# Performance work log

Hardware: AMD Instinct MI355X
Metric: run time of the kernel (lower is better)

Reference implementation:

```python
"""Hybrid bidirectional encoder trunk (Hymba-style parallel head groups).

Each layer: RMSNorm -> one combined input projection whose columns are split among
  A) chunked gMLP spatial gating (6 heads x 128 ch, 128-position chunks, full 128x128 W_s),
  B) FNet Fourier mixing (4 groups x 128 ch, Re of orthonormal 2-D DFT over (positions, group channels)),
  C) bidirectional S5 diagonal SSM (48 groups x 16 ch, 64 complex states per group, ZOH,
     associative scan each direction, Re(C h) + D u, then GELU + sigmoid GLU),
per-mixer output RMSNorm, concat -> one output projection -> residual; then RMSNorm -> SwiGLU FFN -> residual.
Final RMSNorm. Two request batches share all weights.
Inputs: x_prompt (BATCH, SEQ, D_MODEL), x_sample (DEC_BATCH, DEC_SEQ, D_MODEL).
Outputs: (y_prompt (BATCH, SEQ, D_MODEL), y_sample (DEC_BATCH, DEC_SEQ, D_MODEL)).
"""
import math
import jax, jax.numpy as jnp
from jax import lax

D_MODEL = 2048
BATCH = 4
SEQ = 4096
DEPTH = 2
DEC_BATCH = 2
DEC_SEQ = 4096

MIX_WIDTH = D_MODEL
A_HEADS = 6
A_HEAD_DIM = 128
A_WIDTH = A_HEADS * A_HEAD_DIM
CHUNK = 128
B_HEADS = 4
B_HEAD_DIM = 128
B_WIDTH = B_HEADS * B_HEAD_DIM
C_WIDTH = MIX_WIDTH - A_WIDTH - B_WIDTH
C_GROUP = 16
C_GROUPS = C_WIDTH // C_GROUP
C_STATE = 64
IN_WIDTH = 2 * A_WIDTH + B_WIDTH + C_WIDTH
D_FF = -(-8 * D_MODEL // (3 * 256)) * 256
EPS = 1e-6


def rms_norm(x, g):
    xf = x.astype(jnp.float32)
    y = xf * lax.rsqrt(jnp.mean(xf * xf, axis=-1, keepdims=True) + EPS)
    return (y * g.astype(jnp.float32)).astype(x.dtype)


def gmlp_mixer(z, v_gain, w_s, b_s):
    nb, s, _ = z.shape
    z = jax.nn.gelu(z)
    u, v = jnp.split(z, 2, axis=-1)
    v = rms_norm(v.reshape(nb, s, A_HEADS, A_HEAD_DIM), v_gain.reshape(A_HEADS, A_HEAD_DIM))
    vc = v.reshape(nb, s // CHUNK, CHUNK, A_HEADS, A_HEAD_DIM)
    mixed = jnp.einsum('hqk,bnkhd->bnqhd', w_s, vc) + b_s.T[None, None, :, :, None]
    return u * mixed.reshape(nb, s, A_WIDTH)


def fourier_mixer(z):
    nb, s, _ = z.shape
    zh = z.reshape(nb, s, B_HEADS, B_HEAD_DIM).astype(jnp.float32)
    f = jnp.fft.fft2(zh, axes=(1, 3), norm='ortho').real
    return f.reshape(nb, s, B_WIDTH).astype(z.dtype)


def _complex_diag_scan(a_re, a_im, x_re, x_im, reverse):
    def combine(e1, e2):
        a1r, a1i, x1r, x1i = e1
        a2r, a2i, x2r, x2i = e2
        return (a2r * a1r - a2i * a1i,
                a2r * a1i + a2i * a1r,
                a2r * x1r - a2i * x1i + x2r,
                a2r * x1i + a2i * x1r + x2i)
    ar = jnp.broadcast_to(a_re, x_re.shape)
    ai = jnp.broadcast_to(a_im, x_re.shape)
    _, _, hr, hi = lax.associative_scan(combine, (ar, ai, x_re, x_im), axis=1, reverse=reverse)
    return hr, hi


def s5_mixer(z, lam_re, lam_im, log_step, b_re, b_im, c_re, c_im, d_skip, w_glu, b_glu):
    nb, s, _ = z.shape
    f32 = jnp.float32
    u = z.reshape(nb, s, C_GROUPS, C_GROUP).astype(f32)
    lr = lam_re.astype(f32)
    li = lam_im.astype(f32)
    step = jnp.exp(log_step.astype(f32))[..., None]
    mag = jnp.exp(lr * step)
    ab_re = mag * jnp.cos(li * step)
    ab_im = mag * jnp.sin(li * step)
    den = lr * lr + li * li
    nr = ab_re - 1.0
    q_re = (nr * lr + ab_im * li) / den
    q_im = (ab_im * lr - nr * li) / den
    br = b_re.astype(f32)[None]
    bi = b_im.astype(f32)[None]
    bb_re = q_re[..., None] * br - q_im[..., None] * bi
    bb_im = q_re[..., None] * bi + q_im[..., None] * br
    h_re = 0.0
    h_im = 0.0
    for t, rev in ((0, False), (1, True)):
        xr = jnp.einsum('bsgc,gpc->bsgp', u, bb_re[t])
        xi = jnp.einsum('bsgc,gpc->bsgp', u, bb_im[t])
        hr, hi = _complex_diag_scan(ab_re[t], ab_im[t], xr, xi, rev)
        h_re = h_re + hr
        h_im = h_im + hi
    y = (jnp.einsum('bsgp,gcp->bsgc', h_re, c_re.astype(f32))
         - jnp.einsum('bsgp,gcp->bsgc', h_im, c_im.astype(f32))
         + d_skip.astype(f32).reshape(C_GROUPS, C_GROUP) * u)
    y = jax.nn.gelu(y.reshape(nb, s, C_WIDTH)).astype(z.dtype)
    return y * jax.nn.sigmoid(y @ w_glu + b_glu)


def trunk(x, p):
    for l in range(DEPTH):
        h = rms_norm(x, p['norm1_g'][l])
        zin = h @ p['w_in'][l]
        za = zin[..., :2 * A_WIDTH]
        zb = zin[..., 2 * A_WIDTH:2 * A_WIDTH + B_WIDTH]
        zc = zin[..., 2 * A_WIDTH + B_WIDTH:]
        ya = gmlp_mixer(za, p['a_v_g'][l], p['a_ws'][l], p['a_bs'][l])
        yb = fourier_mixer(zb)
        yc = s5_mixer(zc, p['c_lam_re'][l], p['c_lam_im'][l], p['c_log_step'][l],
                      p['c_b_re'][l], p['c_b_im'][l], p['c_c_re'][l], p['c_c_im'][l],
                      p['c_d'][l], p['c_w_glu'][l], p['c_b_glu'][l])
        og = p['out_norm_g'][l]
        y = jnp.concatenate([
            rms_norm(ya, og[:A_WIDTH]),
            rms_norm(yb, og[A_WIDTH:A_WIDTH + B_WIDTH]),
            rms_norm(yc, og[A_WIDTH + B_WIDTH:])], axis=-1)
        x = x + y @ p['w_out'][l]
        h = rms_norm(x, p['norm2_g'][l])
        x = x + (jax.nn.silu(h @ p['w_gate'][l]) * (h @ p['w_up'][l])) @ p['w_down'][l]
    return rms_norm(x, p['final_g'])


def setup_inputs(seed: int = 0) -> dict:
    key = jax.random.key(seed)
    k = jax.random.split(key, 24)
    f32 = jnp.float32
    nrm = lambda kk, shape, scale: jax.random.normal(kk, shape, f32) * scale
    n_idx = jnp.arange(C_STATE, dtype=f32)
    return {
        'x_prompt': nrm(k[0], (BATCH, SEQ, D_MODEL), 1.0),
        'x_sample': nrm(k[1], (DEC_BATCH, DEC_SEQ, D_MODEL), 1.0),
        'norm1_g': 1.0 + nrm(k[2], (DEPTH, D_MODEL), 0.02),
        'w_in': nrm(k[3], (DEPTH, D_MODEL, IN_WIDTH), D_MODEL ** -0.5),
        'a_v_g': 1.0 + nrm(k[4], (DEPTH, A_WIDTH), 0.02),
        'a_ws': nrm(k[5], (DEPTH, A_HEADS, CHUNK, CHUNK), 0.5 * CHUNK ** -0.5),
        'a_bs': 1.0 + nrm(k[6], (DEPTH, A_HEADS, CHUNK), 0.02),
        'c_lam_re': -0.5 + nrm(k[7], (DEPTH, 2, C_GROUPS, C_STATE), 0.01),
        'c_lam_im': math.pi * n_idx + nrm(k[8], (DEPTH, 2, C_GROUPS, C_STATE), 0.01),
        'c_log_step': jax.random.uniform(k[9], (DEPTH, 2, C_GROUPS), f32, math.log(1e-3), math.log(1e-1)),
        'c_b_re': nrm(k[10], (DEPTH, C_GROUPS, C_STATE, C_GROUP), (2 * C_GROUP) ** -0.5),
        'c_b_im': nrm(k[11], (DEPTH, C_GROUPS, C_STATE, C_GROUP), (2 * C_GROUP) ** -0.5),
        'c_c_re': nrm(k[12], (DEPTH, C_GROUPS, C_GROUP, C_STATE), C_STATE ** -0.5),
        'c_c_im': nrm(k[13], (DEPTH, C_GROUPS, C_GROUP, C_STATE), C_STATE ** -0.5),
        'c_d': nrm(k[14], (DEPTH, C_WIDTH), 1.0),
        'c_w_glu': nrm(k[15], (DEPTH, C_WIDTH, C_WIDTH), C_WIDTH ** -0.5),
        'c_b_glu': nrm(k[16], (DEPTH, C_WIDTH), 0.02),
        'out_norm_g': 1.0 + nrm(k[17], (DEPTH, MIX_WIDTH), 0.02),
        'w_out': nrm(k[18], (DEPTH, MIX_WIDTH, D_MODEL), MIX_WIDTH ** -0.5),
        'norm2_g': 1.0 + nrm(k[19], (DEPTH, D_MODEL), 0.02),
        'w_gate': nrm(k[20], (DEPTH, D_MODEL, D_FF), D_MODEL ** -0.5),
        'w_up': nrm(k[21], (DEPTH, D_MODEL, D_FF), D_MODEL ** -0.5),
        'w_down': nrm(k[22], (DEPTH, D_FF, D_MODEL), D_FF ** -0.5),
        'final_g': 1.0 + nrm(k[23], (D_MODEL,), 0.02),
    }


def reference(x_prompt, x_sample, norm1_g, w_in, a_v_g, a_ws, a_bs, c_lam_re, c_lam_im,
              c_log_step, c_b_re, c_b_im, c_c_re, c_c_im, c_d, c_w_glu, c_b_glu,
              out_norm_g, w_out, norm2_g, w_gate, w_up, w_down, final_g):
    p = dict(norm1_g=norm1_g, w_in=w_in, a_v_g=a_v_g, a_ws=a_ws, a_bs=a_bs,
             c_lam_re=c_lam_re, c_lam_im=c_lam_im, c_log_step=c_log_step,
             c_b_re=c_b_re, c_b_im=c_b_im, c_c_re=c_c_re, c_c_im=c_c_im, c_d=c_d,
             c_w_glu=c_w_glu, c_b_glu=c_b_glu, out_norm_g=out_norm_g, w_out=w_out,
             norm2_g=norm2_g, w_gate=w_gate, w_up=w_up, w_down=w_down, final_g=final_g)
    y_prompt = trunk(x_prompt, p)
    y_sample = trunk(x_sample, p)
    return (y_prompt, y_sample)
```

## Files before the change

kernel.hip:

```cpp
#include <hip/hip_runtime.h>
#include <hip/hip_cooperative_groups.h>
#include <cstdio>
#include <cstdint>
namespace cg = cooperative_groups;

#ifndef MK_ONE_LAUNCH
#define MK_ONE_LAUNCH 1
#endif

#define LAS __attribute__((address_space(3)))
typedef unsigned short bf16_t;
typedef short bf16x8 __attribute__((ext_vector_type(8)));
typedef float f32x4 __attribute__((ext_vector_type(4)));
typedef float f32x2 __attribute__((ext_vector_type(2)));
typedef unsigned u32x4 __attribute__((ext_vector_type(4)));
typedef unsigned u32x2 __attribute__((ext_vector_type(2)));

constexpr int T = 24576, DM = 2048, NBATCH = 6, SEQ = 4096, DFF = 5632, INW = 2816;
constexpr int NGRP = 48, NCHUNK = T / 32;
constexpr float EPS = 1e-6f;
constexpr int NTHREADS = 512;
constexpr int LDS_BYTES = 131072 + 1024;

constexpr size_t WS_WINAC = 0;
constexpr size_t WS_WINBF = WS_WINAC + (size_t)2304 * 2048 * 2;
constexpr size_t WS_WOUT  = WS_WINBF + (size_t)1024 * 2048 * 2;
constexpr size_t WS_WGLU  = WS_WOUT + (size_t)2048 * 2048 * 2;
constexpr size_t WS_WS    = WS_WGLU + (size_t)768 * 768 * 2;
constexpr size_t WS_WGU   = WS_WS + (size_t)6 * 128 * 128 * 2;
constexpr size_t WS_WDOWN = WS_WGU + (size_t)11264 * 2048 * 2;
constexpr size_t WS_DFT   = WS_WDOWN + (size_t)2048 * 5632 * 2;
constexpr size_t WS_AL    = WS_DFT + (size_t)4096 * 8192 * 2;
constexpr size_t WS_APW   = WS_AL + (size_t)48 * 2 * 64 * 2 * 4;
constexpr size_t WS_KT    = WS_APW + (size_t)48 * 2 * 33 * 64 * 2 * 4;
constexpr size_t WS_SLOT1 = WS_KT + (size_t)48 * 2 * 32 * 256 * 4;
constexpr size_t WS_ACT   = WS_SLOT1 + (size_t)T * 2048 * 2;
constexpr size_t WS_ZINA  = WS_ACT;
constexpr size_t WS_ZFT   = WS_ZINA + (size_t)T * 1536 * 2;
constexpr size_t WS_YCPRE = WS_ZFT;
constexpr size_t WS_UCAT  = WS_ZFT + (size_t)512 * 49152 * 2;
constexpr size_t WS_XS    = WS_UCAT + (size_t)48 * 768 * 768 * 2;
constexpr size_t WS_TE    = WS_XS + (size_t)48 * 768 * 256 * 4;
constexpr size_t WS_GM    = WS_TE + (size_t)48 * 512 * 768 * 2;
constexpr size_t WS_MIXEND = WS_GM + (size_t)48 * 256 * 512 * 2;
constexpr size_t WS_HID   = WS_ACT;
constexpr size_t WS_END   = WS_ACT + (size_t)T * 5632 * 2;
static_assert(WS_MIXEND <= WS_END, "mixer buffers must fit under the FFN hidden buffer");

struct Args { const float* in[24]; float* out; unsigned char* ws; int ph_lo, ph_hi; };

__device__ __forceinline__ int tid_l() { int t = threadIdx.x; asm volatile("" : "+v"(t)); return t; }
__device__ __forceinline__ unsigned cvt_pk_bf16(float lo, float hi) { unsigned r; asm("v_cvt_pk_bf16_f32 %0, %1, %2" : "=v"(r) : "v"(lo), "v"(hi)); return r; }
__device__ __forceinline__ float bf_lo(unsigned w) { return __uint_as_float(w << 16); }
__device__ __forceinline__ float bf_hi(unsigned w) { return __uint_as_float(w & 0xffff0000u); }
__device__ __forceinline__ bf16_t f2bf(float f) { return (bf16_t)(cvt_pk_bf16(f, 0.f) & 0xffffu); }
__device__ __forceinline__ float sigmoid_f(float v) { return __builtin_amdgcn_rcpf(1.0f + __builtin_amdgcn_exp2f(-1.4426950409f * v)); }
__device__ __forceinline__ float gelu_tanh(float x) { const float z = x * (1.5957691216f + 0.0713548163f * x * x); return x * sigmoid_f(z); }
__device__ __forceinline__ float wave_sum(float v) {
#pragma unroll
    for (int o = 32; o >= 1; o >>= 1) v += __shfl_xor(v, o);
    return v;
}

namespace pg8 {
constexpr int BM = 256, BK = 64, HALF = 128, HTB = HALF * BK * 2, STAGE_BYTES = 8 * HTB, NXCD = 8, WGM = 8;
__device__ __forceinline__ int lds_byte(int r, int c) { const int st = (r >> 4) * 2 + (c >> 5), rr = r & 15, cc = c & 31, ob = rr * 64 + cc * 2; return st * 1024 + (ob ^ (((ob >> 9) & 1) << 5)); }
__device__ __forceinline__ void stage_rc(int b, int& R, int& C) { const int st = b / 1024, sb = b % 1024, swz = sb ^ (((sb >> 9) & 1) << 5); R = (st >> 1) * 16 + swz / 64; C = (st & 1) * 32 + (swz % 64) / 2; }
__device__ __forceinline__ int perm32(int rho) { const int n = rho >> 4, i = rho & 15; return 8 * (i >> 2) + 4 * n + (i & 3); }

struct Unit { const char* A; const char* B; int pm, pn, grp; };
struct Sched {
    const char* A; const char* B; long gsA, gsB; int lda, ldb, nM, nN, nG, G, c;
    __device__ __forceinline__ bool next(int i, Unit& u) const {
        const int nwg = nM * nN;
        const long L = (long)i * G + c; if (c < 0 || L >= (long)nwg * nG) return false;
        const int grp = (int)(L / nwg); int wgid = (int)(L - (long)grp * nwg);
        { const int q = nwg / NXCD, r = nwg % NXCD, xcd = wgid % NXCD, off = wgid / NXCD; wgid = (xcd < r ? xcd * (q + 1) : r * (q + 1) + (xcd - r) * q) + off; }
        const int nig = WGM * nN, gid = wgid / nig, fm = gid * WGM, gsz = (nM - fm) < WGM ? (nM - fm) : WGM;
        u.pm = fm + ((wgid % nig) % gsz); u.pn = (wgid % nig) / gsz; u.grp = grp;
        u.A = A + (size_t)grp * gsA + (size_t)u.pm * 512 * lda; u.B = B + (size_t)grp * gsB + (size_t)u.pn * 512 * ldb;
        return true;
    }
};

template <class Epi>
__device__ __forceinline__ void gemm_phase(LAS unsigned char* lds, const Sched& S, const int K, const Epi& E) {
    int tid = threadIdx.x; asm volatile("" : "+v"(tid));
    const int wid = __builtin_amdgcn_readfirstlane(tid >> 6), lane = tid & 63, wr = wid >> 2, wc = wid & 3, fr = lane & 15, fq = lane >> 4;
    const int nt = K / BK;
    unsigned voffA[2], voffB[2];
#pragma unroll
    for (int i = 0; i < 2; ++i) { int R, C; stage_rc(tid * 16 + i * 8192, R, C); const int Rb = Epi::PERM ? ((R & ~31) + perm32(R & 31)) : R;
        voffA[i] = (unsigned)(R * S.lda + C) * 2u; voffB[i] = (unsigned)(Rb * S.ldb + C) * 2u; }
    const size_t kstep = (size_t)(BK * 2);
    const size_t hstepA = (size_t)HALF * S.lda * 2, hstepB = (size_t)HALF * S.ldb * 2;
    const unsigned ldsw = (unsigned)wid * 1024u;
    const int aoff = lds_byte(wr * 64 + fr, fq * 8), boff = lds_byte(wc * 32 + fr, fq * 8);
#define PG8_SA(b, h) (((b) * 2 + (h)) * HTB)
#define PG8_SB(b, h) ((4 + (b) * 2 + (h)) * HTB)
#define PG8_STAGE(bufoff, gbase, voff) do { _Pragma("unroll") for (int _i = 0; _i < 2; ++_i) \
        __builtin_amdgcn_global_load_lds((const unsigned*)((const char*)(gbase) + (voff)[_i]), (LAS unsigned*)(lds + (bufoff) + ldsw + _i * 8192), 16, 0, 0); } while (0)
#define PG8_LDA(dst, b, h) do { _Pragma("unroll") for (int m = 0; m < 4; ++m) _Pragma("unroll") for (int k = 0; k < 2; ++k) dst[m][k] = *(const LAS bf16x8*)(lds + PG8_SA(b, h) + aoff + m * 2048 + k * 1024); } while (0)
#define PG8_LDB(dst, b, h) do { _Pragma("unroll") for (int n = 0; n < 2; ++n) _Pragma("unroll") for (int k = 0; k < 2; ++k) dst[n][k] = *(const LAS bf16x8*)(lds + PG8_SB(b, h) + boff + n * 2048 + k * 1024); } while (0)
#define PG8_MMA(ai, bj, At, Bt) do { __builtin_amdgcn_s_setprio(1); _Pragma("unroll") for (int m = 0; m < 4; ++m) _Pragma("unroll") for (int n = 0; n < 2; ++n) _Pragma("unroll") for (int k = 0; k < 2; ++k) \
        acc[ai][bj][m][n] = __builtin_amdgcn_mfma_f32_16x16x32_bf16(Bt[n][k], At[m][k], acc[ai][bj][m][n], 0, 0, 0); __builtin_amdgcn_s_setprio(0); } while (0)
#define PG8_WAIT_V(n) asm volatile("s_waitcnt vmcnt(" #n ")" ::: "memory")
#define PG8_WAIT_L(n) asm volatile("s_waitcnt lgkmcnt(" #n ")" ::: "memory")
#define PG8_BAR __builtin_amdgcn_s_barrier()
#define PG8_SCHED __builtin_amdgcn_sched_barrier(0)
    Unit cur, nxt; int ui = 0;
    if (!S.next(0, cur)) return;
    f32x4 acc[2][2][4][2];
#pragma unroll
    for (int a = 0; a < 2; ++a)
#pragma unroll
        for (int b = 0; b < 2; ++b)
#pragma unroll
            for (int m = 0; m < 4; ++m)
// ... 37 lines not shown
        cur = nxt; cA = nA; cB = nB; ++ui;
        if (wr == 1) PG8_BAR;
    }
    PG8_WAIT_V(0);
    PG8_BAR;
#undef PG8_SA
#undef PG8_SB
#undef PG8_STAGE
#undef PG8_LDA
#undef PG8_LDB
#undef PG8_MMA
#undef PG8_WAIT_V
#undef PG8_WAIT_L
#undef PG8_BAR
#undef PG8_SCHED
}
}
using pg8::Unit;
typedef const f32x4 (&AccRef)[2][2][4][2];

__device__ __forceinline__ u32x4 pack8(f32x4 v0, f32x4 v1) { u32x4 w; w.x = cvt_pk_bf16(v0[0], v0[1]); w.y = cvt_pk_bf16(v0[2], v0[3]); w.z = cvt_pk_bf16(v1[0], v1[1]); w.w = cvt_pk_bf16(v1[2], v1[3]); return w; }
__device__ __forceinline__ f32x4 gelu4(f32x4 v) { return (f32x4){gelu_tanh(v[0]), gelu_tanh(v[1]), gelu_tanh(v[2]), gelu_tanh(v[3])}; }

struct EpiWin { static constexpr bool PERM = true; bf16_t* zina; bf16_t* ucat;
    __device__ __forceinline__ void operator()(AccRef acc, const Unit& u, int wr, int wc, int fr, int fq) const {
        const int row0 = u.pm * 256 + wr * 64 + fr;
        if (u.pn < 6) {
            const int col0 = u.pn * 256 + wc * 32 + 8 * fq;
#pragma unroll
            for (int ai = 0; ai < 2; ++ai)
#pragma unroll
                for (int m = 0; m < 4; ++m) { bf16_t* rowp = zina + (size_t)(row0 + ai * 128 + m * 16) * 1536 + col0;
#pragma unroll
                    for (int bj = 0; bj < 2; ++bj) *(u32x4*)(rowp + bj * 128) = pack8(gelu4(acc[ai][bj][m][0]), gelu4(acc[ai][bj][m][1])); }
        } else {
            const int cc0 = (u.pn - 6) * 256 + wc * 32 + 8 * fq;
#pragma unroll
            for (int ai = 0; ai < 2; ++ai)
#pragma unroll
                for (int m = 0; m < 4; ++m) { const int t = row0 + ai * 128 + m * 16, n = t >> 5, j = t & 31;
#pragma unroll
                    for (int bj = 0; bj < 2; ++bj) { const int cc = cc0 + bj * 128, g = cc >> 4, c0 = cc & 15;
                        *(u32x4*)(ucat + ((size_t)(g * 768 + n) * 768 + j * 16 + c0)) = pack8(acc[ai][bj][m][0], acc[ai][bj][m][1]); } }
        }
    } };
struct EpiZft { static constexpr bool PERM = true; bf16_t* zft;
    __device__ __forceinline__ void operator()(AccRef acc, const Unit& u, int wr, int wc, int fr, int fq) const {
        const int row0 = u.pm * 256 + wr * 64 + fr, t0 = u.pn * 256 + wc * 32 + 8 * fq;
#pragma unroll
        for (int ai = 0; ai < 2; ++ai)
#pragma unroll
            for (int m = 0; m < 4; ++m) { const int r = row0 + ai * 128 + m * 16, ri = r >> 9, gc = r & 511;
#pragma unroll
                for (int bj = 0; bj < 2; ++bj) { const int t = t0 + bj * 128, b = t >> 12, n = t & 4095;
                    *(u32x4*)(zft + ((size_t)(gc * 6 + b) * 8192 + ri * 4096 + n)) = pack8(acc[ai][bj][m][0], acc[ai][bj][m][1]); } }
    } };
struct EpiFour { static constexpr bool PERM = true; bf16_t* y;
    __device__ __forceinline__ void operator()(AccRef acc, const Unit& u, int wr, int wc, int fr, int fq) const {
        const int row0 = u.grp * 4096 + u.pm * 256 + wr * 64 + fr, col0 = 768 + u.pn * 256 + wc * 32 + 8 * fq;
#pragma unroll
        for (int ai = 0; ai < 2; ++ai)
#pragma unroll
            for (int m = 0; m < 4; ++m) { bf16_t* rowp = y + (size_t)(row0 + ai * 128 + m * 16) * 2048 + col0;
#pragma unroll
                for (int bj = 0; bj < 2; ++bj) *(u32x4*)(rowp + bj * 128) = pack8(acc[ai][bj][m][0], acc[ai][bj][m][1]); }
    } };
struct EpiXs { static constexpr bool PERM = false; float* xs;
    __device__ __forceinline__ void operator()(AccRef acc, const Unit& u, int wr, int wc, int fr, int fq) const {
        const int row0 = u.pm * 256 + wr * 64 + fr, col0 = wc * 32 + 4 * fq;
#pragma unroll
        for (int ai = 0; ai < 2; ++ai)
#pragma unroll
            for (int m = 0; m < 4; ++m) { float* rowp = xs + ((size_t)u.grp * 768 + row0 + ai * 128 + m * 16) * 256 + col0;
#pragma unroll
                for (int bj = 0; bj < 2; ++bj)
#pragma unroll
                    for (int n = 0; n < 2; ++n) *(f32x4*)(rowp + bj * 128 + n * 16) = acc[ai][bj][m][n]; }
    } };
struct EpiYc { static constexpr bool PERM = true; bf16_t* ycpre;
    __device__ __forceinline__ void operator()(AccRef acc, const Unit& u, int wr, int wc, int fr, int fq) const {
        const int row0 = u.pm * 256 + wr * 64 + fr, col0 = u.pn * 256 + wc * 32 + 8 * fq;
#pragma unroll
        for (int ai = 0; ai < 2; ++ai)
#pragma unroll
            for (int m = 0; m < 4; ++m) { const int n = row0 + ai * 128 + m * 16;
#pragma unroll
                for (int bj = 0; bj < 2; ++bj) { const int col = col0 + bj * 128, i = col >> 4, c0 = col & 15;
                    *(u32x4*)(ycpre + ((size_t)(n * 32 + i) * 768 + u.grp * 16 + c0)) = pack8(gelu4(acc[ai][bj][m][0]), gelu4(acc[ai][bj][m][1])); } }
    } };
struct EpiGlu { static constexpr bool PERM = true; const bf16_t* ycpre; const float* bias; bf16_t* y;
    __device__ __forceinline__ void operator()(AccRef acc, const Unit& u, int wr, int wc, int fr, int fq) const {
        const int row0 = u.pm * 256 + wr * 64 + fr, col0 = u.pn * 256 + wc * 32 + 8 * fq;
        f32x4 bv[2][2];
#pragma unroll
        for (int bj = 0; bj < 2; ++bj)
#pragma unroll
            for (int n = 0; n < 2; ++n) bv[bj][n] = *(const f32x4*)(bias + col0 + bj * 128 + 4 * n);
#pragma unroll
        for (int ai = 0; ai < 2; ++ai)
#pragma unroll
            for (int m = 0; m < 4; ++m) { const size_t t = (size_t)(row0 + ai * 128 + m * 16);
#pragma unroll
                for (int bj = 0; bj < 2; ++bj) { const int col = col0 + bj * 128;
                    const u32x4 yc = *(const u32x4*)(ycpre + t * 768 + col);
                    const f32x4 v0 = acc[ai][bj][m][0] + bv[bj][0], v1 = acc[ai][bj][m][1] + bv[bj][1];
                    const f32x4 o0 = (f32x4){bf_lo(yc.x) * sigmoid_f(v0[0]), bf_hi(yc.x) * sigmoid_f(v0[1]), bf_lo(yc.y) * sigmoid_f(v0[2]), bf_hi(yc.y) * sigmoid_f(v0[3])};
                    const f32x4 o1 = (f32x4){bf_lo(yc.z) * sigmoid_f(v1[0]), bf_hi(yc.z) * sigmoid_f(v1[1]), bf_lo(yc.w) * sigmoid_f(v1[2]), bf_hi(yc.w) * sigmoid_f(v1[3])};
                    *(u32x4*)(y + t * 2048 + 1280 + col) = pack8(o0, o1); } }
    } };
struct EpiRes { static constexpr bool PERM = false; float* x;
    __device__ __forceinline__ void operator()(AccRef acc, const Unit& u, int wr, int wc, int fr, int fq) const {
        const int row0 = u.pm * 256 + wr * 64 + fr, col0 = u.pn * 256 + wc * 32 + 4 * fq;
#pragma unroll
        for (int ai = 0; ai < 2; ++ai) {
            float* base = x + (size_t)(row0 + ai * 128) * 2048 + col0;
            f32x4 ld[4][2][2];
#pragma unroll
            for (int m = 0; m < 4; ++m)
#pragma unroll
                for (int bj = 0; bj < 2; ++bj)
#pragma unroll
                    for (int n = 0; n < 2; ++n) ld[m][bj][n] = *(const f32x4*)(base + (size_t)m * 16 * 2048 + bj * 128 + n * 16);
#pragma unroll
            for (int m = 0; m < 4; ++m)
#pragma unroll
                for (int bj = 0; bj < 2; ++bj)
#pragma unroll
                    for (int n = 0; n < 2; ++n) *(f32x4*)(base + (size_t)m * 16 * 2048 + bj * 128 + n * 16) = ld[m][bj][n] + acc[ai][bj][m][n];
            asm volatile("" ::: "memory"); }
    } };
struct EpiSwi { static constexpr bool PERM = true; bf16_t* hid;
    __device__ __forceinline__ void operator()(AccRef acc, const Unit& u, int wr, int wc, int fr, int fq) const {
        const int row0 = u.pm * 256 + wr * 64 + fr, col0 = u.pn * 128 + wc * 32 + 8 * fq;
#pragma unroll
        for (int ai = 0; ai < 2; ++ai)
#pragma unroll
            for (int m = 0; m < 4; ++m) {
                f32x4 o[2];
#pragma unroll
                for (int n = 0; n < 2; ++n) { const f32x4 g = acc[ai][0][m][n], up = acc[ai][1][m][n];
                    o[n] = (f32x4){g[0] * sigmoid_f(g[0]) * up[0], g[1] * sigmoid_f(g[1]) * up[1], g[2] * sigmoid_f(g[2]) * up[2], g[3] * sigmoid_f(g[3]) * up[3]}; }
                *(u32x4*)(hid + (size_t)(row0 + ai * 128 + m * 16) * 5632 + col0) = pack8(o[0], o[1]); }
    } };

struct TrDesc { const float* src; int ldsrc, K, c0, nc; bf16_t* dst; int mode, doff; };
__device__ __forceinline__ void transpose_tile(LAS unsigned char* lds, const TrDesc& d, int tile) {
    const int tid = tid_l(), nkt = d.K >> 6, kt = tile % nkt, ct = tile / nkt;
    LAS bf16_t* tl = (LAS bf16_t*)lds;
    { const int k = tid >> 3, n8 = (tid & 7) * 8;
      const float* s = d.src + (size_t)(kt * 64 + k) * d.ldsrc + d.c0 + ct * 256 + n8;
      f32x4 v[4][2];
#pragma unroll
      for (int q = 0; q < 4; ++q) { v[q][0] = *(const f32x4*)(s + q * 64); v[q][1] = *(const f32x4*)(s + q * 64 + 4); }
#pragma unroll
// ... 142 lines not shown
    const int tid = tid_l(), g = task & 3, k0 = (task >> 2) * 64;
    LAS float* Wt = (LAS float*)lds;
    LAS float* tc = Wt + 64 * 128; LAS float* ts = tc + 128;
    { const int k = tid >> 3, c16 = (tid & 7) * 16; const float* s = w_in_l + (size_t)(k0 + k) * INW + 1536 + g * 128 + c16;
#pragma unroll
      for (int q = 0; q < 4; ++q) *(LAS f32x4*)(Wt + k * 128 + c16 + q * 4) = *(const f32x4*)(s + q * 4); }
    if (tid < 128) { float sn, cs; sincospif((float)tid * (1.0f / 64.0f), &sn, &cs); tc[tid] = cs; ts[tid] = sn; }
    __syncthreads();
    const int cp = tid & 127, kq = tid >> 7;
    float aC[16], aS[16];
#pragma unroll
    for (int kk = 0; kk < 16; ++kk) { aC[kk] = 0.f; aS[kk] = 0.f; }
    for (int c = 0; c < 128; ++c) { const int idx = (c * cp) & 127; const float vc = tc[idx], vs = ts[idx];
#pragma unroll
        for (int kk = 0; kk < 16; ++kk) { const float w = Wt[(kq * 16 + kk) * 128 + c]; aC[kk] += w * vc; aS[kk] += w * vs; } }
    bf16_t* dc = dst + (size_t)(g * 128 + cp) * 2048 + k0 + kq * 16; bf16_t* ds = dst + (size_t)(512 + g * 128 + cp) * 2048 + k0 + kq * 16;
    u32x4 w; w.x = cvt_pk_bf16(aC[0], aC[1]); w.y = cvt_pk_bf16(aC[2], aC[3]); w.z = cvt_pk_bf16(aC[4], aC[5]); w.w = cvt_pk_bf16(aC[6], aC[7]); *(u32x4*)dc = w;
    w.x = cvt_pk_bf16(aC[8], aC[9]); w.y = cvt_pk_bf16(aC[10], aC[11]); w.z = cvt_pk_bf16(aC[12], aC[13]); w.w = cvt_pk_bf16(aC[14], aC[15]); *(u32x4*)(dc + 8) = w;
    w.x = cvt_pk_bf16(aS[0], aS[1]); w.y = cvt_pk_bf16(aS[2], aS[3]); w.z = cvt_pk_bf16(aS[4], aS[5]); w.w = cvt_pk_bf16(aS[6], aS[7]); *(u32x4*)ds = w;
    w.x = cvt_pk_bf16(aS[8], aS[9]); w.y = cvt_pk_bf16(aS[10], aS[11]); w.z = cvt_pk_bf16(aS[12], aS[13]); w.w = cvt_pk_bf16(aS[14], aS[15]); *(u32x4*)(ds + 8) = w;
    __syncthreads();
}

__device__ __forceinline__ void dft_gen(LAS unsigned char* lds, bf16_t* dft, int bx, int G) {
    const int tid = tid_l();
    LAS float* tab = (LAS float*)lds;
    for (int i = tid; i < 4096; i += NTHREADS) tab[i] = cospif((float)i * (1.0f / 2048.0f)) * 0.0013810679320049757f;
    __syncthreads();
    for (int k = bx; k < 4096; k += G)
        for (int e8 = tid; e8 < 1024; e8 += NTHREADS) { const int col8 = e8 * 8, ri = col8 >> 12, n0 = col8 & 4095; float v[8];
#pragma unroll
            for (int j = 0; j < 8; ++j) { const int idx = (k * (n0 + j)) & 4095; v[j] = ri == 0 ? tab[idx] : -tab[(idx - 1024) & 4095]; }
            u32x4 w; w.x = cvt_pk_bf16(v[0], v[1]); w.y = cvt_pk_bf16(v[2], v[3]); w.z = cvt_pk_bf16(v[4], v[5]); w.w = cvt_pk_bf16(v[6], v[7]);
            *(u32x4*)(dft + (size_t)k * 8192 + col8) = w; }
    __syncthreads();
}

template <int MODE>
__device__ __forceinline__ void rms_rows(const float* xp, const float* xs, float* xres, const float* gain, bf16_t* outb, int bx, int G) {
    const int tid = tid_l(), lane = tid & 63, wave = tid >> 6;
    f32x4 gv[8];
#pragma unroll
    for (int it = 0; it < 8; ++it) gv[it] = *(const f32x4*)(gain + it * 256 + lane * 4);
    for (int row = bx * 8 + wave; row < T; row += G * 8) {
        const float* src = MODE == 0 ? (row < 16384 ? xp + (size_t)row * 2048 : xs + (size_t)(row - 16384) * 2048) : xres + (size_t)row * 2048;
        f32x4 v[8]; float ss = 0.f;
#pragma unroll
        for (int it = 0; it < 8; ++it) { v[it] = *(const f32x4*)(src + it * 256 + lane * 4); ss += v[it][0] * v[it][0] + v[it][1] * v[it][1] + v[it][2] * v[it][2] + v[it][3] * v[it][3]; }
        ss = wave_sum(ss);
        const float r = 1.0f / sqrtf(ss * (1.0f / 2048.0f) + EPS);
#pragma unroll
        for (int it = 0; it < 8; ++it) {
            const f32x4 o = v[it] * r * gv[it];
            if (MODE == 0) *(f32x4*)(xres + (size_t)row * 2048 + it * 256 + lane * 4) = v[it];
            if (MODE == 2) *(f32x4*)(xres + (size_t)row * 2048 + it * 256 + lane * 4) = o;
            else { u32x2 w; w.x = cvt_pk_bf16(o[0], o[1]); w.y = cvt_pk_bf16(o[2], o[3]); *(u32x2*)(outb + (size_t)row * 2048 + it * 256 + lane * 4) = w; }
        }
// ... 76 lines not shown
    if (idx >= 48 * 6 * 128) return;
    const int p = idx & 63, dir = (idx >> 6) & 1, b = (idx >> 7) % 6, g = idx / 768;
    const f32x2 aL = *(const f32x2*)(ALp + ((g * 2 + dir) * 64 + p) * 2);
    float hr = 0.f, hi = 0.f;
#pragma unroll 8
    for (int s = 0; s < 128; ++s) { const int c = dir == 0 ? s : 127 - s; const size_t chunk = (size_t)g * 768 + b * 128 + c;
        const f32x2 x = *(const f32x2*)(xs + chunk * 256 + dir * 128 + p * 2);
        *(unsigned*)(ucat + chunk * 768 + 512 + dir * 128 + p * 2) = cvt_pk_bf16(hr, hi);
        const float nr = aL.x * hr - aL.y * hi + x.x, ni = aL.x * hi + aL.y * hr + x.y; hr = nr; hi = ni; }
}

constexpr int N_PHASES = 23;
__global__ void __launch_bounds__(NTHREADS, 2) mega_fwd(Args a) {
    extern __shared__ __attribute__((aligned(16))) unsigned char lds_raw[];
    LAS unsigned char* lds = (LAS unsigned char*)lds_raw;
    cg::grid_group grid = cg::this_grid();
#define WINAC ((bf16_t*)(ws + WS_WINAC))
#define WINBF ((bf16_t*)(ws + WS_WINBF))
#define WOUT  ((bf16_t*)(ws + WS_WOUT))
#define WGLU  ((bf16_t*)(ws + WS_WGLU))
#define WSB   ((bf16_t*)(ws + WS_WS))
#define WGU   ((bf16_t*)(ws + WS_WGU))
#define WDOWN ((bf16_t*)(ws + WS_WDOWN))
#define DFT   ((bf16_t*)(ws + WS_DFT))
#define AL    ((float*)(ws + WS_AL))
#define SLOT1 ((bf16_t*)(ws + WS_SLOT1))
#define ZINA  ((bf16_t*)(ws + WS_ZINA))
#define ZFT   ((bf16_t*)(ws + WS_ZFT))
#define YCPRE ((bf16_t*)(ws + WS_YCPRE))
#define UCAT  ((bf16_t*)(ws + WS_UCAT))
#define XS    ((float*)(ws + WS_XS))
#define TE    ((bf16_t*)(ws + WS_TE))
#define GM    ((bf16_t*)(ws + WS_GM))
#define HID   ((bf16_t*)(ws + WS_HID))
    int ph = 0;
#ifndef ONLY_PH
#define ONLY_PH -1
#endif
#ifndef PROBE_DUP
#define PROBE_DUP -1
#endif
#define PH_BEGIN(k) if ((ONLY_PH < 0 || ONLY_PH == (k)) && ph >= a.ph_lo && ph < a.ph_hi) { const int nrep_ = ((k) == PROBE_DUP) ? 2 : 1; for (int rep_ = 0; rep_ < nrep_; ++rep_) { unsigned char* ws = a.ws; float* X = a.out; int bx = blockIdx.x, G = gridDim.x; asm volatile("; PHASEMARK %4" : "+s"(ws), "+s"(X), "+s"(bx), "+s"(G) : "i"(k));
#define PH_END   if (rep_ + 1 < nrep_) grid.sync(); } if (ph + 1 < a.ph_hi) grid.sync(); } ++ph;

#pragma unroll 1
    for (int l = 0; l < 2; ++l) {
        PH_BEGIN(0)
            for (int g = bx; g < NGRP; g += G) s5_group_a(lds, a, l, g);
            for (int t = G - 1 - bx; t < NGRP * 8; t += G) s5_ktab(lds, a, l, t);
            for (int t = (bx + G - 48) % G; t < 128; t += G) winbf_task(lds, a.in[3] + (size_t)l * 2048 * INW, WINBF, t);
            if (l == 0) dft_gen(lds, DFT, bx, G);
            {
                const float* s = a.in[5] + (size_t)l * 6 * 128 * 128;
                for (int i = bx * NTHREADS + tid_l(); i < 6 * 128 * 128 / 2; i += G * NTHREADS) ((unsigned*)WSB)[i] = cvt_pk_bf16(s[2 * i], s[2 * i + 1]);
            }
            {
                const TrDesc td[7] = {
                    {a.in[3] + (size_t)l * 2048 * INW, INW, 2048, 0, 1536, WINAC, 0, 0},
                    {a.in[3] + (size_t)l * 2048 * INW, INW, 2048, 2048, 768, WINAC, 0, 1536},
                    {a.in[18] + (size_t)l * 2048 * 2048, 2048, 2048, 0, 2048, WOUT, 0, 0},
                    {a.in[15] + (size_t)l * 768 * 768, 768, 768, 0, 768, WGLU, 0, 0},
                    {a.in[20] + (size_t)l * 2048 * DFF, DFF, 2048, 0, DFF, WGU, 1, 0},
                    {a.in[21] + (size_t)l * 2048 * DFF, DFF, 2048, 0, DFF, WGU, 2, 0},
                    {a.in[22] + (size_t)l * DFF * 2048, 2048, DFF, 0, 2048, WDOWN, 0, 0}};
                const int ntile[7] = {32 * 6, 32 * 3, 32 * 8, 12 * 3, 32 * 22, 32 * 22, 88 * 8};
#pragma unroll
                for (int m = 0; m < 7; ++m) for (int t = bx; t < ntile[m]; t += G) transpose_tile(lds, td[m], t);
            }
            if (l == 0) rms_rows<0>(a.in[0], a.in[1], X, a.in[2], SLOT1, bx, G);
            else        rms_rows<1>(nullptr, nullptr, X, a.in[2] + l * 2048, SLOT1, bx, G);
        PH_END
        PH_BEGIN(1)
            { pg8::Sched S{(const char*)SLOT1, (const char*)WINAC, 0, 0, 2048, 2048, T / 256, 9, 1, G, bx}; EpiWin E{ZINA, UCAT}; pg8::gemm_phase(lds, S, 2048, E); }
            { pg8::Sched S{(const char*)WINBF, (const char*)SLOT1, 0, 0, 2048, 2048, 4, T / 256, 1, G, G - 1 - bx}; EpiZft E{ZFT}; pg8::gemm_phase(lds, S, 2048, E); }
        PH_END
        PH_BEGIN(2)
            const int nF = (G * 3) / 4, nR = G - nF;
            if (bx < nF) { pg8::Sched S{(const char*)DFT, (const char*)ZFT, 0, 8192 * 2, 8192, 49152, 16, 2, NBATCH, nF, bx}; EpiFour E{SLOT1}; pg8::gemm_phase(lds, S, 8192, E); }
            else {
                { pg8::Sched S{(const char*)UCAT, (const char*)GM, (long)768 * 768 * 2, (long)256 * 512 * 2, 768, 512, 3, 1, NGRP, nR, bx - nF}; EpiXs E{XS}; pg8::gemm_phase(lds, S, 512, E); }
                for (int t = bx - nF; t < 192 * 6; t += nR) gmlp_task(lds, ZINA, WSB, a.in[4] + l * 768, a.in[6] + l * 768, SLOT1, t);
            }
        PH_END
        PH_BEGIN(3)
            if (bx < 72) carry_scan(XS, AL, UCAT, bx);
            else for (int t = bx - 72; t < NGRP * 4; t += G - 72) s5_te(a, l, t);
        PH_END
        PH_BEGIN(4)
            { pg8::Sched S{(const char*)UCAT, (const char*)TE, (long)768 * 768 * 2, (long)512 * 768 * 2, 768, 768, 3, 2, NGRP, G, bx}; EpiYc E{YCPRE}; pg8::gemm_phase(lds, S, 768, E); }
        PH_END
        PH_BEGIN(5)
            { pg8::Sched S{(const char*)YCPRE, (const char*)WGLU, 0, 0, 768, 768, T / 256, 3, 1, G, bx}; EpiGlu E{YCPRE, a.in[16] + l * 768, SLOT1}; pg8::gemm_phase(lds, S, 768, E); }
        PH_END
        PH_BEGIN(6)
            outnorm_rows(SLOT1, a.in[17] + l * 2048, bx, G);
        PH_END
        PH_BEGIN(7)
            { pg8::Sched S{(const char*)SLOT1, (const char*)WOUT, 0, 0, 2048, 2048, T / 256, 8, 1, G, bx}; EpiRes E{X}; pg8::gemm_phase(lds, S, 2048, E); }
        PH_END
        PH_BEGIN(8)
            rms_rows<1>(nullptr, nullptr, X, a.in[19] + l * 2048, SLOT1, bx, G);
        PH_END
        PH_BEGIN(9)
            { pg8::Sched S{(const char*)SLOT1, (const char*)WGU, 0, 0, 2048, 2048, T / 256, 44, 1, G, bx}; EpiSwi E{HID}; pg8::gemm_phase(lds, S, 2048, E); }
        PH_END
        PH_BEGIN(10)
            { pg8::Sched S{(const char*)HID, (const char*)WDOWN, 0, 0, DFF, DFF, T / 256, 8, 1, G, bx}; EpiRes E{X}; pg8::gemm_phase(lds, S, DFF, E); }
        PH_END
    }
    PH_BEGIN(11)
        rms_rows<2>(nullptr, nullptr, X, a.in[23], nullptr, bx, G);
    PH_END
#undef PH_BEGIN
#undef PH_END
}

extern "C" void kernel_launch(void* const* d_in, const int* in_sizes, int n_in, void* d_out, int out_size, void* d_ws, size_t ws_size, hipStream_t stream) {
    static int grid = 0;
    if (grid == 0) {
        if (n_in != 24 || out_size != T * DM || ws_size < WS_END) { fprintf(stderr, "kernel_launch: unexpected shapes / workspace (n_in %d out %d ws %zu need %zu)\n", n_in, out_size, ws_size, (size_t)WS_END); grid = -1; return; }
        int dev = 0, cus = 0, per_cu = 0;
        if (hipGetDevice(&dev) != hipSuccess || hipDeviceGetAttribute(&cus, hipDeviceAttributeMultiprocessorCount, dev) != hipSuccess) { grid = -1; return; }
        if (hipFuncSetAttribute((const void*)mega_fwd, hipFuncAttributeMaxDynamicSharedMemorySize, LDS_BYTES) != hipSuccess) { fprintf(stderr, "kernel_launch: hipFuncSetAttribute failed\n"); grid = -1; return; }
        if (hipOccupancyMaxActiveBlocksPerMultiprocessor(&per_cu, (const void*)mega_fwd, NTHREADS, LDS_BYTES) != hipSuccess || per_cu < 1) { fprintf(stderr, "kernel_launch: occupancy query says %d\n", per_cu); per_cu = 1; }
        (void)hipGetLastError();
        grid = cus * 1;
    }
    if (grid < 0) return;
    Args a{};
    for (int i = 0; i < 24; ++i) a.in[i] = (const float*)d_in[i];
// ... 14 lines not shown
```

Baseline: 5.767 ms.

## Replace dense 4096-point DFT GEMM with radix-16 FFT pass plus 256-point DFT GEMM

The Fourier mixer previously multiplied by a dense 4096x8192 DFT matrix along the sequence axis. It now uses a Cooley-Tukey split. A scalar radix-16 FFT pass with twiddles writes to a new VT buffer, followed by a batched 256-point DFT GEMM against a small D256 table. The Zft epilogue and the B-operand address mapping change to produce the interleaved layout, and the phase schedule moves the second GEMM into phase 3 next to s5_te. This cuts the DFT FLOPs sharply but adds a bandwidth-heavy scalar FFT pass with strided bf16 stores, plus an extra bf16 rounding stage.

```diff
diff --git a/kernel.hip b/kernel.hip
--- a/kernel.hip
+++ b/kernel.hip
@@ -30,6 +30,8 @@
 constexpr size_t WS_WGU   = WS_WS + (size_t)6 * 128 * 128 * 2;
 constexpr size_t WS_WDOWN = WS_WGU + (size_t)11264 * 2048 * 2;
 constexpr size_t WS_DFT   = WS_WDOWN + (size_t)2048 * 5632 * 2;
+constexpr size_t WS_VT    = WS_DFT;
+constexpr size_t WS_D256  = WS_DFT + (size_t)49152 * 512 * 2;
 constexpr size_t WS_AL    = WS_DFT + (size_t)4096 * 8192 * 2;
 constexpr size_t WS_APW   = WS_AL + (size_t)48 * 2 * 64 * 2 * 4;
 constexpr size_t WS_KT    = WS_APW + (size_t)48 * 2 * 33 * 64 * 2 * 4;
@@ -70,7 +72,7 @@
 
 struct Unit { const char* A; const char* B; int pm, pn, grp; };
 struct Sched {
-    const char* A; const char* B; long gsA, gsB; int lda, ldb, nM, nN, nG, G, c;
+    const char* A; const char* B; long gsA, gsB; int lda, ldb, nM, nN, nG, G, c, bmap;
     __device__ __forceinline__ bool next(int i, Unit& u) const {
         const int nwg = nM * nN;
         const long L = (long)i * G + c; if (c < 0 || L >= (long)nwg * nG) return false;
@@ -78,7 +80,7 @@
         { const int q = nwg / NXCD, r = nwg % NXCD, xcd = wgid % NXCD, off = wgid / NXCD; wgid = (xcd < r ? xcd * (q + 1) : r * (q + 1) + (xcd - r) * q) + off; }
         const int nig = WGM * nN, gid = wgid / nig, fm = gid * WGM, gsz = (nM - fm) < WGM ? (nM - fm) : WGM;
         u.pm = fm + ((wgid % nig) % gsz); u.pn = (wgid % nig) / gsz; u.grp = grp;
-        u.A = A + (size_t)grp * gsA + (size_t)u.pm * 512 * lda; u.B = B + (size_t)grp * gsB + (size_t)u.pn * 512 * ldb;
+        u.A = A + (size_t)grp * gsA + (size_t)u.pm * 512 * lda; u.B = B + (size_t)grp * gsB + (bmap ? (size_t)((u.pn >> 4) * 4096 + (u.pn & 15) * 16) * 2 * ldb : (size_t)u.pn * 512 * ldb);
         return true;
     }
 };
@@ -91,9 +93,10 @@
     unsigned voffA[2], voffB[2];
 #pragma unroll
     for (int i = 0; i < 2; ++i) { int R, C; stage_rc(tid * 16 + i * 8192, R, C); const int Rb = Epi::PERM ? ((R & ~31) + perm32(R & 31)) : R;
-        voffA[i] = (unsigned)(R * S.lda + C) * 2u; voffB[i] = (unsigned)(Rb * S.ldb + C) * 2u; }
+        const int RbT = Epi::BMAP ? ((Rb >> 4) + 256 * (Rb & 15)) : Rb;
+        voffA[i] = (unsigned)(R * S.lda + C) * 2u; voffB[i] = (unsigned)(RbT * S.ldb + C) * 2u; }
     const size_t kstep = (size_t)(BK * 2);
-    const size_t hstepA = (size_t)HALF * S.lda * 2, hstepB = (size_t)HALF * S.ldb * 2;
+    const size_t hstepA = (size_t)HALF * S.lda * 2, hstepB = (size_t)(Epi::BMAP ? 8 : HALF) * S.ldb * 2;
     const unsigned ldsw = (unsigned)wid * 1024u;
     const int aoff = lds_byte(wr * 64 + fr, fq * 8), boff = lds_byte(wc * 32 + fr, fq * 8);
 #define PG8_SA(b, h) (((b) * 2 + (h)) * HTB)
@@ -177,7 +180,7 @@
 __device__ __forceinline__ u32x4 pack8(f32x4 v0, f32x4 v1) { u32x4 w; w.x = cvt_pk_bf16(v0[0], v0[1]); w.y = cvt_pk_bf16(v0[2], v0[3]); w.z = cvt_pk_bf16(v1[0], v1[1]); w.w = cvt_pk_bf16(v1[2], v1[3]); return w; }
 __device__ __forceinline__ f32x4 gelu4(f32x4 v) { return (f32x4){gelu_tanh(v[0]), gelu_tanh(v[1]), gelu_tanh(v[2]), gelu_tanh(v[3])}; }
 
-struct EpiWin { static constexpr bool PERM = true; bf16_t* zina; bf16_t* ucat;
+struct EpiWin { static constexpr bool PERM = true; static constexpr int BMAP = 0; bf16_t* zina; bf16_t* ucat;
     __device__ __forceinline__ void operator()(AccRef acc, const Unit& u, int wr, int wc, int fr, int fq) const {
         const int row0 = u.pm * 256 + wr * 64 + fr;
         if (u.pn < 6) {
@@ -199,28 +202,28 @@
                         *(u32x4*)(ucat + ((size_t)(g * 768 + n) * 768 + j * 16 + c0)) = pack8(acc[ai][bj][m][0], acc[ai][bj][m][1]); } }
         }
     } };
-struct EpiZft { static constexpr bool PERM = true; bf16_t* zft;
+struct EpiZft2 { static constexpr bool PERM = true; static constexpr int BMAP = 1; bf16_t* zf2;
     __device__ __forceinline__ void operator()(AccRef acc, const Unit& u, int wr, int wc, int fr, int fq) const {
-        const int row0 = u.pm * 256 + wr * 64 + fr, t0 = u.pn * 256 + wc * 32 + 8 * fq;
+        const int row0 = u.pm * 256 + wr * 64 + fr, b = u.pn >> 4, n1b = (u.pn & 15) * 16 + 2 * wc + (fq >> 1), n20 = (fq & 1) * 8;
 #pragma unroll
         for (int ai = 0; ai < 2; ++ai)
 #pragma unroll
             for (int m = 0; m < 4; ++m) { const int r = row0 + ai * 128 + m * 16, ri = r >> 9, gc = r & 511;
 #pragma unroll
-                for (int bj = 0; bj < 2; ++bj) { const int t = t0 + bj * 128, b = t >> 12, n = t & 4095;
-                    *(u32x4*)(zft + ((size_t)(gc * 6 + b) * 8192 + ri * 4096 + n)) = pack8(acc[ai][bj][m][0], acc[ai][bj][m][1]); } }
+                for (int bj = 0; bj < 2; ++bj) { const int n1 = n1b + 8 * bj;
+                    *(u32x4*)(zf2 + ((((size_t)b * 512 + gc) * 256 + n1) * 32 + ri * 16 + n20)) = pack8(acc[ai][bj][m][0], acc[ai][bj][m][1]); } }
     } };
-struct EpiFour { static constexpr bool PERM = true; bf16_t* y;
+struct EpiFour2 { static constexpr bool PERM = true; static constexpr int BMAP = 0; bf16_t* y;
     __device__ __forceinline__ void operator()(AccRef acc, const Unit& u, int wr, int wc, int fr, int fq) const {
-        const int row0 = u.grp * 4096 + u.pm * 256 + wr * 64 + fr, col0 = 768 + u.pn * 256 + wc * 32 + 8 * fq;
+        const int bk = u.pn >> 1, b = bk >> 4, k2 = bk & 15, col0 = 768 + (u.pn & 1) * 256 + wc * 32 + 8 * fq, k10 = wr * 64 + fr;
 #pragma unroll
         for (int ai = 0; ai < 2; ++ai)
 #pragma unroll
-            for (int m = 0; m < 4; ++m) { bf16_t* rowp = y + (size_t)(row0 + ai * 128 + m * 16) * 2048 + col0;
+            for (int m = 0; m < 4; ++m) { const int k1 = k10 + ai * 128 + m * 16; bf16_t* rowp = y + (size_t)(b * 4096 + 16 * k1 + k2) * 2048 + col0;
 #pragma unroll
                 for (int bj = 0; bj < 2; ++bj) *(u32x4*)(rowp + bj * 128) = pack8(acc[ai][bj][m][0], acc[ai][bj][m][1]); }
     } };
-struct EpiXs { static constexpr bool PERM = false; float* xs;
+struct EpiXs { static constexpr bool PERM = false; static constexpr int BMAP = 0; float* xs;
     __device__ __forceinline__ void operator()(AccRef acc, const Unit& u, int wr, int wc, int fr, int fq) const {
         const int row0 = u.pm * 256 + wr * 64 + fr, col0 = wc * 32 + 4 * fq;
 #pragma unroll
@@ -232,7 +235,7 @@
 #pragma unroll
                     for (int n = 0; n < 2; ++n) *(f32x4*)(rowp + bj * 128 + n * 16) = acc[ai][bj][m][n]; }
     } };
-struct EpiYc { static constexpr bool PERM = true; bf16_t* ycpre;
+struct EpiYc { static constexpr bool PERM = true; static constexpr int BMAP = 0; bf16_t* ycpre;
     __device__ __forceinline__ void operator()(AccRef acc, const Unit& u, int wr, int wc, int fr, int fq) const {
         const int row0 = u.pm * 256 + wr * 64 + fr, col0 = u.pn * 256 + wc * 32 + 8 * fq;
 #pragma unroll
@@ -243,7 +246,7 @@
                 for (int bj = 0; bj < 2; ++bj) { const int col = col0 + bj * 128, i = col >> 4, c0 = col & 15;
                     *(u32x4*)(ycpre + ((size_t)(n * 32 + i) * 768 + u.grp * 16 + c0)) = pack8(gelu4(acc[ai][bj][m][0]), gelu4(acc[ai][bj][m][1])); } }
     } };
-struct EpiGlu { static constexpr bool PERM = true; const bf16_t* ycpre; const float* bias; bf16_t* y;
+struct EpiGlu { static constexpr bool PERM = true; static constexpr int BMAP = 0; const bf16_t* ycpre; const float* bias; bf16_t* y;
     __device__ __forceinline__ void operator()(AccRef acc, const Unit& u, int wr, int wc, int fr, int fq) const {
         const int row0 = u.pm * 256 + wr * 64 + fr, col0 = u.pn * 256 + wc * 32 + 8 * fq;
         f32x4 bv[2][2];
@@ -263,7 +266,7 @@
                     const f32x4 o1 = (f32x4){bf_lo(yc.z) * sigmoid_f(v1[0]), bf_hi(yc.z) * sigmoid_f(v1[1]), bf_lo(yc.w) * sigmoid_f(v1[2]), bf_hi(yc.w) * sigmoid_f(v1[3])};
                     *(u32x4*)(y + t * 2048 + 1280 + col) = pack8(o0, o1); } }
     } };
-struct EpiRes { static constexpr bool PERM = false; float* x;
+struct EpiRes { static constexpr bool PERM = false; static constexpr int BMAP = 0; float* x;
     __device__ __forceinline__ void operator()(AccRef acc, const Unit& u, int wr, int wc, int fr, int fq) const {
         const int row0 = u.pm * 256 + wr * 64 + fr, col0 = u.pn * 256 + wc * 32 + 4 * fq;
 #pragma unroll
@@ -284,7 +287,7 @@
                     for (int n = 0; n < 2; ++n) *(f32x4*)(base + (size_t)m * 16 * 2048 + bj * 128 + n * 16) = ld[m][bj][n] + acc[ai][bj][m][n];
             asm volatile("" ::: "memory"); }
     } };
-struct EpiSwi { static constexpr bool PERM = true; bf16_t* hid;
+struct EpiSwi { static constexpr bool PERM = true; static constexpr int BMAP = 0; bf16_t* hid;
     __device__ __forceinline__ void operator()(AccRef acc, const Unit& u, int wr, int wc, int fr, int fq) const {
         const int row0 = u.pm * 256 + wr * 64 + fr, col0 = u.pn * 128 + wc * 32 + 8 * fq;
 #pragma unroll
@@ -473,17 +476,50 @@
     __syncthreads();
 }
 
-__device__ __forceinline__ void dft_gen(LAS unsigned char* lds, bf16_t* dft, int bx, int G) {
+__device__ __forceinline__ void d256_gen(bf16_t* d256, int bx, int G) {
+    for (int idx = bx * NTHREADS + tid_l(); idx < 256 * 512; idx += G * NTHREADS) { const int k1 = idx >> 9, ri = (idx >> 8) & 1, n1 = idx & 255, e = (n1 * k1) & 255;
+        float sn, cs; sincospif((float)e * (1.0f / 128.0f), &sn, &cs);
+        d256[idx] = f2bf((ri == 0 ? cs : -sn) * 0.0013810679320049757f); }
+}
+__device__ __forceinline__ void fft16_pass(LAS unsigned char* lds, const bf16_t* zf2, bf16_t* vt, int bx, int G) {
     const int tid = tid_l();
-    LAS float* tab = (LAS float*)lds;
-    for (int i = tid; i < 4096; i += NTHREADS) tab[i] = cospif((float)i * (1.0f / 2048.0f)) * 0.0013810679320049757f;
-    __syncthreads();
-    for (int k = bx; k < 4096; k += G)
-        for (int e8 = tid; e8 < 1024; e8 += NTHREADS) { const int col8 = e8 * 8, ri = col8 >> 12, n0 = col8 & 4095; float v[8];
-#pragma unroll
-            for (int j = 0; j < 8; ++j) { const int idx = (k * (n0 + j)) & 4095; v[j] = ri == 0 ? tab[idx] : -tab[(idx - 1024) & 4095]; }
-            u32x4 w; w.x = cvt_pk_bf16(v[0], v[1]); w.y = cvt_pk_bf16(v[2], v[3]); w.z = cvt_pk_bf16(v[4], v[5]); w.w = cvt_pk_bf16(v[6], v[7]);
-            *(u32x4*)(dft + (size_t)k * 8192 + col8) = w; }
+    LAS float* tw = (LAS float*)lds;
+    for (int i = tid; i < 4096; i += NTHREADS) { float sn, cs; sincospif((float)i * (1.0f / 2048.0f), &sn, &cs); tw[2 * i] = cs; tw[2 * i + 1] = sn; }
+    __syncthreads();
+    const int n1 = tid & 255, sub = tid >> 8;
+    for (int task = bx * 2 + sub; task < 3072; task += G * 2) {
+        const bf16_t* src = zf2 + ((size_t)task * 256 + n1) * 32;
+        const u32x4 w0 = *(const u32x4*)src, w1 = *(const u32x4*)(src + 8), w2 = *(const u32x4*)(src + 16), w3 = *(const u32x4*)(src + 24);
+        float zr[16], zi[16];
+#pragma unroll
+        for (int e = 0; e < 4; ++e) { zr[2 * e] = bf_lo(w0[e]); zr[2 * e + 1] = bf_hi(w0[e]); zr[8 + 2 * e] = bf_lo(w1[e]); zr[8 + 2 * e + 1] = bf_hi(w1[e]);
+                                      zi[2 * e] = bf_lo(w2[e]); zi[2 * e + 1] = bf_hi(w2[e]); zi[8 + 2 * e] = bf_lo(w3[e]); zi[8 + 2 * e + 1] = bf_hi(w3[e]); }
+        float Ar[4][4], Ai[4][4];
+#pragma unroll
+        for (int q = 0; q < 4; ++q) {
+            const float s0r = zr[q] + zr[8 + q], s0i = zi[q] + zi[8 + q], s1r = zr[q] - zr[8 + q], s1i = zi[q] - zi[8 + q];
+            const float s2r = zr[4 + q] + zr[12 + q], s2i = zi[4 + q] + zi[12 + q], s3r = zr[4 + q] - zr[12 + q], s3i = zi[4 + q] - zi[12 + q];
+            Ar[q][0] = s0r + s2r; Ai[q][0] = s0i + s2i; Ar[q][2] = s0r - s2r; Ai[q][2] = s0i - s2i;
+            Ar[q][1] = s1r - s3i; Ai[q][1] = s1i + s3r; Ar[q][3] = s1r + s3i; Ai[q][3] = s1i - s3r; }
+        const float c1 = 0.9238795325f, s1 = 0.3826834324f, c2 = 0.7071067812f;
+#define CMUL(xr, xi, cr, ci) { const float t_ = xr * (cr) - xi * (ci); xi = xr * (ci) + xi * (cr); xr = t_; }
+        CMUL(Ar[1][1], Ai[1][1], c1, s1) CMUL(Ar[1][2], Ai[1][2], c2, c2) CMUL(Ar[1][3], Ai[1][3], s1, c1)
+        CMUL(Ar[2][1], Ai[2][1], c2, c2) CMUL(Ar[2][2], Ai[2][2], 0.f, 1.f) CMUL(Ar[2][3], Ai[2][3], -c2, c2)
+        CMUL(Ar[3][1], Ai[3][1], s1, c1) CMUL(Ar[3][2], Ai[3][2], -c2, c2) CMUL(Ar[3][3], Ai[3][3], -c1, -s1)
+#undef CMUL
+        float xr[16], xi[16];
+#pragma unroll
+        for (int r = 0; r < 4; ++r) {
+            const float s0r = Ar[0][r] + Ar[2][r], s0i = Ai[0][r] + Ai[2][r], s1r = Ar[0][r] - Ar[2][r], s1i = Ai[0][r] - Ai[2][r];
+            const float s2r = Ar[1][r] + Ar[3][r], s2i = Ai[1][r] + Ai[3][r], s3r = Ar[1][r] - Ar[3][r], s3i = Ai[1][r] - Ai[3][r];
+            xr[r] = s0r + s2r; xi[r] = s0i + s2i; xr[r + 8] = s0r - s2r; xi[r + 8] = s0i - s2i;
+            xr[r + 4] = s1r - s3i; xi[r + 4] = s1i + s3r; xr[r + 12] = s1r + s3i; xi[r + 12] = s1i - s3r; }
+        const int b = task >> 9, gc = task & 511;
+        bf16_t* dst = vt + ((size_t)(b * 16) * 512 + gc) * 512 + n1;
+#pragma unroll
+        for (int k2 = 0; k2 < 16; ++k2) { const int idx = (n1 * k2) & 4095; const float c = tw[2 * idx], sn = tw[2 * idx + 1];
+            dst[(size_t)k2 * 512 * 512] = f2bf(xr[k2] * c - xi[k2] * sn); dst[(size_t)k2 * 512 * 512 + 256] = f2bf(xr[k2] * sn + xi[k2] * c); }
+    }
     __syncthreads();
 }
 
@@ -606,7 +642,8 @@
 #define WSB   ((bf16_t*)(ws + WS_WS))
 #define WGU   ((bf16_t*)(ws + WS_WGU))
 #define WDOWN ((bf16_t*)(ws + WS_WDOWN))
-#define DFT   ((bf16_t*)(ws + WS_DFT))
+#define VT    ((bf16_t*)(ws + WS_VT))
+#define D256  ((bf16_t*)(ws + WS_D256))
 #define AL    ((float*)(ws + WS_AL))
 #define SLOT1 ((bf16_t*)(ws + WS_SLOT1))
 #define ZINA  ((bf16_t*)(ws + WS_ZINA))
@@ -633,7 +670,7 @@
             for (int g = bx; g < NGRP; g += G) s5_group_a(lds, a, l, g);
             for (int t = G - 1 - bx; t < NGRP * 8; t += G) s5_ktab(lds, a, l, t);
             for (int t = (bx + G - 48) % G; t < 128; t += G) winbf_task(lds, a.in[3] + (size_t)l * 2048 * INW, WINBF, t);
-            if (l == 0) dft_gen(lds, DFT, bx, G);
+            if (l == 0) d256_gen(D256, bx, G);
             {
                 const float* s = a.in[5] + (size_t)l * 6 * 128 * 128;
                 for (int i = bx * NTHREADS + tid_l(); i < 6 * 128 * 128 / 2; i += G * NTHREADS) ((unsigned*)WSB)[i] = cvt_pk_bf16(s[2 * i], s[2 * i + 1]);
@@ -655,41 +692,39 @@
             else        rms_rows<1>(nullptr, nullptr, X, a.in[2] + l * 2048, SLOT1, bx, G);
         PH_END
         PH_BEGIN(1)
-            { pg8::Sched S{(const char*)SLOT1, (const char*)WINAC, 0, 0, 2048, 2048, T / 256, 9, 1, G, bx}; EpiWin E{ZINA, UCAT}; pg8::gemm_phase(lds, S, 2048, E); }
-            { pg8::Sched S{(const char*)WINBF, (const char*)SLOT1, 0, 0, 2048, 2048, 4, T / 256, 1, G, G - 1 - bx}; EpiZft E{ZFT}; pg8::gemm_phase(lds, S, 2048, E); }
+            { pg8::Sched S{(const char*)SLOT1, (const char*)WINAC, 0, 0, 2048, 2048, T / 256, 9, 1, G, bx, 0}; EpiWin E{ZINA, UCAT}; pg8::gemm_phase(lds, S, 2048, E); }
+            { pg8::Sched S{(const char*)WINBF, (const char*)SLOT1, 0, 0, 2048, 2048, 4, T / 256, 1, G, G - 1 - bx, 1}; EpiZft2 E{ZFT}; pg8::gemm_phase(lds, S, 2048, E); }
         PH_END
         PH_BEGIN(2)
-            const int nF = (G * 3) / 4, nR = G - nF;
-            if (bx < nF) { pg8::Sched S{(const char*)DFT, (const char*)ZFT, 0, 8192 * 2, 8192, 49152, 16, 2, NBATCH, nF, bx}; EpiFour E{SLOT1}; pg8::gemm_phase(lds, S, 8192, E); }
-            else {
-                { pg8::Sched S{(const char*)UCAT, (const char*)GM, (long)768 * 768 * 2, (long)256 * 512 * 2, 768, 512, 3, 1, NGRP, nR, bx - nF}; EpiXs E{XS}; pg8::gemm_phase(lds, S, 512, E); }
-                for (int t = bx - nF; t < 192 * 6; t += nR) gmlp_task(lds, ZINA, WSB, a.in[4] + l * 768, a.in[6] + l * 768, SLOT1, t);
-            }
+            fft16_pass(lds, ZFT, VT, bx, G);
+            { pg8::Sched S{(const char*)UCAT, (const char*)GM, (long)768 * 768 * 2, (long)256 * 512 * 2, 768, 512, 3, 1, NGRP, G, bx, 0}; EpiXs E{XS}; pg8::gemm_phase(lds, S, 512, E); }
+            for (int t = G - 1 - bx; t < 192 * 6; t += G) gmlp_task(lds, ZINA, WSB, a.in[4] + l * 768, a.in[6] + l * 768, SLOT1, t);
         PH_END
         PH_BEGIN(3)
             if (bx < 72) carry_scan(XS, AL, UCAT, bx);
-            else for (int t = bx - 72; t < NGRP * 4; t += G - 72) s5_te(a, l, t);
+            else { for (int t = bx - 72; t < NGRP * 4; t += G - 72) s5_te(a, l, t);
+                pg8::Sched S{(const char*)D256, (const char*)VT, 0, 0, 512, 512, 1, 192, 1, G - 72, bx - 72, 0}; EpiFour2 E{SLOT1}; pg8::gemm_phase(lds, S, 512, E); }
         PH_END
         PH_BEGIN(4)
-            { pg8::Sched S{(const char*)UCAT, (const char*)TE, (long)768 * 768 * 2, (long)512 * 768 * 2, 768, 768, 3, 2, NGRP, G, bx}; EpiYc E{YCPRE}; pg8::gemm_phase(lds, S, 768, E); }
+            { pg8::Sched S{(const char*)UCAT, (const char*)TE, (long)768 * 768 * 2, (long)512 * 768 * 2, 768, 768, 3, 2, NGRP, G, bx, 0}; EpiYc E{YCPRE}; pg8::gemm_phase(lds, S, 768, E); }
         PH_END
         PH_BEGIN(5)
-            { pg8::Sched S{(const char*)YCPRE, (const char*)WGLU, 0, 0, 768, 768, T / 256, 3, 1, G, bx}; EpiGlu E{YCPRE, a.in[16] + l * 768, SLOT1}; pg8::gemm_phase(lds, S, 768, E); }
+            { pg8::Sched S{(const char*)YCPRE, (const char*)WGLU, 0, 0, 768, 768, T / 256, 3, 1, G, bx, 0}; EpiGlu E{YCPRE, a.in[16] + l * 768, SLOT1}; pg8::gemm_phase(lds, S, 768, E); }
         PH_END
         PH_BEGIN(6)
             outnorm_rows(SLOT1, a.in[17] + l * 2048, bx, G);
         PH_END
         PH_BEGIN(7)
-            { pg8::Sched S{(const char*)SLOT1, (const char*)WOUT, 0, 0, 2048, 2048, T / 256, 8, 1, G, bx}; EpiRes E{X}; pg8::gemm_phase(lds, S, 2048, E); }
+            { pg8::Sched S{(const char*)SLOT1, (const char*)WOUT, 0, 0, 2048, 2048, T / 256, 8, 1, G, bx, 0}; EpiRes E{X}; pg8::gemm_phase(lds, S, 2048, E); }
         PH_END
         PH_BEGIN(8)
             rms_rows<1>(nullptr, nullptr, X, a.in[19] + l * 2048, SLOT1, bx, G);
         PH_END
         PH_BEGIN(9)
-            { pg8::Sched S{(const char*)SLOT1, (const char*)WGU, 0, 0, 2048, 2048, T / 256, 44, 1, G, bx}; EpiSwi E{HID}; pg8::gemm_phase(lds, S, 2048, E); }
+            { pg8::Sched S{(const char*)SLOT1, (const char*)WGU, 0, 0, 2048, 2048, T / 256, 44, 1, G, bx, 0}; EpiSwi E{HID}; pg8::gemm_phase(lds, S, 2048, E); }
         PH_END
         PH_BEGIN(10)
-            { pg8::Sched S{(const char*)HID, (const char*)WDOWN, 0, 0, DFF, DFF, T / 256, 8, 1, G, bx}; EpiRes E{X}; pg8::gemm_phase(lds, S, DFF, E); }
+            { pg8::Sched S{(const char*)HID, (const char*)WDOWN, 0, 0, DFF, DFF, T / 256, 8, 1, G, bx, 0}; EpiRes E{X}; pg8::gemm_phase(lds, S, DFF, E); }
         PH_END
     }
     PH_BEGIN(11)
```

New measurement: 5.423 ms. 6.0% less time.
